# Kernel optimization log

Measured on AMD Instinct MI355X. Metric: run time of the kernel, lower is better.

## Reference

```python
"""Two layers of a conditioned hybrid decoder trunk (causal).

Each layer: macaron half-step SwiGLU FFN -> parallel token mixing (RG-LRU branch,
short gated-conv branch, multi-head latent attention branch, all fed by one combined
input projection, each mapped to D_MODEL, merged by per-channel sigmoid gates, then one
output projection) -> macaron half-step SwiGLU FFN. Every sub-layer is pre-RMSNorm with
adaLN shift/scale/gate from a per-sequence conditioning vector c. One final RMSNorm.

Inputs:  x (BATCH, SEQ, D_MODEL) f32, c (BATCH, D_MODEL) f32, positions (BATCH, SEQ) int32,
         per-layer parameters stacked on a leading DEPTH axis.
Output:  (BATCH, SEQ, D_MODEL).
"""
import jax, jax.numpy as jnp
from jax import lax

D_MODEL = 2048
BATCH = 8
SEQ = 2048
DEPTH = 2

LRU_WIDTH = 1024
LRU_BLOCKS = 8
LRU_BLOCK = LRU_WIDTH // LRU_BLOCKS
LRU_CONV = 4
LRU_C = 8.0
SC_WIDTH = 1024
SC_CONV = 3
N_HEADS = 16
QK_NOPE = 128
QK_ROPE = 64
V_HEAD = 128
KV_RANK = 512
ROPE_THETA = 10000.0
Q_BLOCK = 128
N_BRANCH = 3
D_FF = 5632
N_MOD = 9
EPS = 1e-6
IN_WIDTH = 2 * LRU_WIDTH + 3 * SC_WIDTH + N_HEADS * (QK_NOPE + QK_ROPE) + KV_RANK + QK_ROPE + N_BRANCH * D_MODEL


def _in_sizes():
    return (LRU_WIDTH, LRU_WIDTH, SC_WIDTH, SC_WIDTH, SC_WIDTH,
            N_HEADS * (QK_NOPE + QK_ROPE), KV_RANK, QK_ROPE, N_BRANCH * D_MODEL)


def _split_last(x, sizes):
    idx, acc = [], 0
    for s in sizes[:-1]:
        acc += s
        idx.append(acc)
    return jnp.split(x, idx, axis=-1)


def rmsnorm(x, g):
    xf = x.astype(jnp.float32)
    y = xf * lax.rsqrt(jnp.mean(xf * xf, axis=-1, keepdims=True) + EPS)
    return (y * g.astype(jnp.float32)).astype(x.dtype)


def modulate(h, shift, scale):
    return h * (1 + scale[:, None, :]) + shift[:, None, :]


def causal_depthwise_conv(x, w):
    K, C = w.shape
    return lax.conv_general_dilated(
        x, w[:, None, :].astype(x.dtype), window_strides=(1,), padding=[(K - 1, 0)],
        dimension_numbers=('NWC', 'WIO', 'NWC'), feature_group_count=C)


def swiglu(h, w13, w2):
    g, u = jnp.split(h @ w13, 2, axis=-1)
    return (jax.nn.silu(g) * u) @ w2


def rope_angles(positions):
    half = QK_ROPE // 2
    inv = ROPE_THETA ** (-jnp.arange(half, dtype=jnp.float32) / half)
    ang = positions.astype(jnp.float32)[..., None] * inv
    return jnp.cos(ang), jnp.sin(ang)


def apply_rope(x, cos, sin):
    x1, x2 = jnp.split(x.astype(jnp.float32), 2, axis=-1)
    return jnp.concatenate([x1 * cos - x2 * sin, x2 * cos + x1 * sin], axis=-1).astype(x.dtype)


def rg_lru(x, wa, ba, wx, bx, lam):
    B, S, _ = x.shape
    xb = x.reshape(B, S, LRU_BLOCKS, LRU_BLOCK)
    r = jax.nn.sigmoid(jnp.einsum('bsgi,gij->bsgj', xb, wa).reshape(B, S, LRU_WIDTH) + ba)
    i = jax.nn.sigmoid(jnp.einsum('bsgi,gij->bsgj', xb, wx).reshape(B, S, LRU_WIDTH) + bx)
    log_a = (-LRU_C * jax.nn.softplus(-lam.astype(jnp.float32))) * r.astype(jnp.float32)
    a = jnp.exp(log_a)
    b = jnp.sqrt(-jnp.expm1(2.0 * log_a)) * (i * x).astype(jnp.float32)

    def combine(left, right):
        a1, b1 = left
        a2, b2 = right
        return a1 * a2, a2 * b1 + b2

    _, h = lax.associative_scan(combine, (a, b), axis=1)
    return h.astype(x.dtype)


def mla_attention(q, kv_lat, k_pe, positions, kv_norm_g, w_ukv):
    B, S, _ = q.shape
    q = q.reshape(B, S, N_HEADS, QK_NOPE + QK_ROPE)
    q_nope, q_pe = q[..., :QK_NOPE], q[..., QK_NOPE:]
    cos, sin = rope_angles(positions)
    q_pe = apply_rope(q_pe, cos[:, :, None, :], sin[:, :, None, :])
    k_pe = apply_rope(k_pe, cos, sin)
    kv = (rmsnorm(kv_lat, kv_norm_g) @ w_ukv).reshape(B, S, N_HEADS, QK_NOPE + V_HEAD)
    k_nope, v = kv[..., :QK_NOPE], kv[..., QK_NOPE:]
    scale = (QK_NOPE + QK_ROPE) ** -0.5
    outs = []
    for blk in range(S // Q_BLOCK):
        q0 = blk * Q_BLOCK
        kend = q0 + Q_BLOCK
        s = (jnp.einsum('bqhd,bkhd->bhqk', q_nope[:, q0:kend], k_nope[:, :kend])
             + jnp.einsum('bqhr,bkr->bhqk', q_pe[:, q0:kend], k_pe[:, :kend]))
        s = s.astype(jnp.float32) * scale
        mask = jnp.arange(kend)[None, :] <= (q0 + jnp.arange(Q_BLOCK))[:, None]
        s = jnp.where(mask, s, -jnp.inf)
        p = jax.nn.softmax(s, axis=-1).astype(v.dtype)
        outs.append(jnp.einsum('bhqk,bkhd->bqhd', p, v[:, :kend]))
    return jnp.concatenate(outs, axis=1).reshape(B, S, N_HEADS * V_HEAD)


def hybrid_layer(x, mod, positions, norm_g, ffn_w13, ffn_w2, w_in, lru_conv_w, lru_conv_b,
                 lru_wa, lru_ba, lru_wx, lru_bx, lru_lambda, lru_out, sc_conv_w, sc_out,
                 mla_kv_norm_g, mla_w_ukv, mla_out, w_o):
    sh1, sc1, g1, shm, scm, gm, sh2, sc2, g2 = jnp.split(mod, N_MOD, axis=-1)
    B, S, _ = x.shape

    h = modulate(rmsnorm(x, norm_g[0]), sh1, sc1)
    x = x + 0.5 * g1[:, None, :] * swiglu(h, ffn_w13[0], ffn_w2[0])

    h = modulate(rmsnorm(x, norm_g[1]), shm, scm)
    (lru_x, lru_gate, sc_b, sc_c, sc_x, q, kv_lat, k_pe, gate_logits) = _split_last(h @ w_in, _in_sizes())

    xr = causal_depthwise_conv(lru_x, lru_conv_w) + lru_conv_b
    y_lru = (rg_lru(xr, lru_wa, lru_ba, lru_wx, lru_bx, lru_lambda) * jax.nn.gelu(lru_gate)) @ lru_out

    y_sc = (sc_b * causal_depthwise_conv(sc_c * sc_x, sc_conv_w)) @ sc_out

    y_mla = mla_attention(q, kv_lat, k_pe, positions, mla_kv_norm_g, mla_w_ukv) @ mla_out

    gates = jax.nn.sigmoid(gate_logits.reshape(B, S, N_BRANCH, D_MODEL))
    merged = gates[:, :, 0] * y_lru + gates[:, :, 1] * y_sc + gates[:, :, 2] * y_mla
    x = x + gm[:, None, :] * (merged @ w_o)

    h = modulate(rmsnorm(x, norm_g[2]), sh2, sc2)
    x = x + 0.5 * g2[:, None, :] * swiglu(h, ffn_w13[1], ffn_w2[1])
    return x


def _dense(key, shape, fan_in, gain=1.0):
    return jax.random.normal(key, shape, jnp.float32) * (gain * fan_in ** -0.5)


def setup_inputs(seed: int = 0) -> dict:
    key = jax.random.key(seed)
    ks = jax.random.split(key, 24)
    L = DEPTH
    x = jax.random.normal(ks[0], (BATCH, SEQ, D_MODEL), jnp.float32)
    c = jax.random.normal(ks[1], (BATCH, D_MODEL), jnp.float32)
    positions = jnp.broadcast_to(jnp.arange(SEQ, dtype=jnp.int32)[None, :], (BATCH, SEQ))
    ada_w = _dense(ks[2], (L, D_MODEL, N_MOD * D_MODEL), D_MODEL, 0.5)
    ada_b = 0.02 * jax.random.normal(ks[3], (L, N_MOD * D_MODEL), jnp.float32)
    norm_g = 1.0 + 0.1 * jax.random.normal(ks[4], (L, 3, D_MODEL), jnp.float32)
    ffn_w13 = _dense(ks[5], (L, 2, D_MODEL, 2 * D_FF), D_MODEL)
    ffn_w2 = _dense(ks[6], (L, 2, D_FF, D_MODEL), D_FF)
    w_in = _dense(ks[7], (L, D_MODEL, IN_WIDTH), D_MODEL)
    lru_conv_w = _dense(ks[8], (L, LRU_CONV, LRU_WIDTH), LRU_CONV)
    lru_conv_b = 0.02 * jax.random.normal(ks[9], (L, LRU_WIDTH), jnp.float32)
    lru_wa = _dense(ks[10], (L, LRU_BLOCKS, LRU_BLOCK, LRU_BLOCK), LRU_BLOCK)
    lru_ba = 0.02 * jax.random.normal(ks[11], (L, LRU_WIDTH), jnp.float32)
    lru_wx = _dense(ks[12], (L, LRU_BLOCKS, LRU_BLOCK, LRU_BLOCK), LRU_BLOCK)
    lru_bx = 0.02 * jax.random.normal(ks[13], (L, LRU_WIDTH), jnp.float32)
    u = jax.random.uniform(ks[14], (L, LRU_WIDTH), jnp.float32, 0.9, 0.999)
    a0 = u ** (1.0 / LRU_C)
    lru_lambda = jnp.log(a0) - jnp.log1p(-a0)
    lru_out = _dense(ks[15], (L, LRU_WIDTH, D_MODEL), LRU_WIDTH)
    sc_conv_w = _dense(ks[16], (L, SC_CONV, SC_WIDTH), SC_CONV)
    sc_out = _dense(ks[17], (L, SC_WIDTH, D_MODEL), SC_WIDTH)
    mla_kv_norm_g = 1.0 + 0.1 * jax.random.normal(ks[18], (L, KV_RANK), jnp.float32)
    mla_w_ukv = _dense(ks[19], (L, KV_RANK, N_HEADS * (QK_NOPE + V_HEAD)), KV_RANK)
    mla_out = _dense(ks[20], (L, N_HEADS * V_HEAD, D_MODEL), N_HEADS * V_HEAD)
    w_o = _dense(ks[21], (L, D_MODEL, D_MODEL), D_MODEL)
    final_norm_g = 1.0 + 0.1 * jax.random.normal(ks[22], (D_MODEL,), jnp.float32)
    return {"x": x, "c": c, "positions": positions, "ada_w": ada_w, "ada_b": ada_b,
            "norm_g": norm_g, "ffn_w13": ffn_w13, "ffn_w2": ffn_w2, "w_in": w_in,
            "lru_conv_w": lru_conv_w, "lru_conv_b": lru_conv_b, "lru_wa": lru_wa,
            "lru_ba": lru_ba, "lru_wx": lru_wx, "lru_bx": lru_bx, "lru_lambda": lru_lambda,
            "lru_out": lru_out, "sc_conv_w": sc_conv_w, "sc_out": sc_out,
            "mla_kv_norm_g": mla_kv_norm_g, "mla_w_ukv": mla_w_ukv, "mla_out": mla_out,
            "w_o": w_o, "final_norm_g": final_norm_g}


def reference(x, c, positions, ada_w, ada_b, norm_g, ffn_w13, ffn_w2, w_in, lru_conv_w,
              lru_conv_b, lru_wa, lru_ba, lru_wx, lru_bx, lru_lambda, lru_out, sc_conv_w,
              sc_out, mla_kv_norm_g, mla_w_ukv, mla_out, w_o, final_norm_g):
    c_act = jax.nn.silu(c)
    for l in range(DEPTH):
        mod = c_act @ ada_w[l] + ada_b[l]
        x = hybrid_layer(x, mod, positions, norm_g[l], ffn_w13[l], ffn_w2[l], w_in[l],
                         lru_conv_w[l], lru_conv_b[l], lru_wa[l], lru_ba[l], lru_wx[l],
                         lru_bx[l], lru_lambda[l], lru_out[l], sc_conv_w[l], sc_out[l],
                         mla_kv_norm_g[l], mla_w_ukv[l], mla_out[l], w_o[l])
    return rmsnorm(x, final_norm_g)
```

## Files before the change

kernel.hip:

```cpp
#include <hip/hip_runtime.h>
#include <cstdio>
#include <cstdint>
#define MK_N_LAUNCHES 1
#define G1_BF16 0
#define FP8_G4 3
#ifndef G1_BF16
#define G1_BF16 1
#endif
#ifndef GATES_U8
#define GATES_U8 1
#endif
namespace pg8 {
#define PG8_LAS __attribute__((address_space(3)))
typedef unsigned short bf16_t;
typedef short bf16x8 __attribute__((ext_vector_type(8)));
typedef float f32x4 __attribute__((ext_vector_type(4)));
typedef unsigned u32x4 __attribute__((ext_vector_type(4)));
typedef int v4i_t __attribute__((ext_vector_type(4)));
typedef int v8i_t __attribute__((ext_vector_type(8)));
constexpr int BM = 256, BK = 64, HALF = 128, HTB = HALF * BK * 2  , STAGE_BYTES = 8 * HTB, NXCD = 8, WGM = 8;

__host__ __device__ __forceinline__ int lds_byte(int r, int c) { const int st = (r >> 4) * 2 + (c >> 5), rr = r & 15, cc = c & 31, ob = rr * 64 + cc * 2; return st * 1024 + (ob ^ (((ob >> 9) & 1) << 5)); }
__host__ __device__ __forceinline__ void stage_rc(int b, int& R, int& C) { const int st = b / 1024, sb = b % 1024, swz = sb ^ (((sb >> 9) & 1) << 5); R = (st >> 1) * 16 + swz / 64; C = (st & 1) * 32 + (swz % 64) / 2; }
__host__ __device__ __forceinline__ int perm32(int rho) { const int n = rho >> 4, i = rho & 15; return 8 * (i >> 2) + 4 * n + (i & 3); }

template <class E> struct has_mid { static constexpr bool value = false; };
struct Unit { int pm, pn; };
struct Gemm { const bf16_t* A; const bf16_t* Bt; int M, N, K; int ld = 0; };
// ... 33 lines not shown
    __device__ __forceinline__ void operator()(f32x4 (&acc)[2][2][4][2], const Unit& u, int wr, int wc, int fr, int fq) const {
        float t = 0.f;
#pragma unroll
        for (int ai = 0; ai < 2; ++ai)
#pragma unroll
            for (int bj = 0; bj < 2; ++bj)
#pragma unroll
                for (int m = 0; m < 4; ++m)
#pragma unroll
                    for (int n = 0; n < 2; ++n) t += acc[ai][bj][m][n][0] + acc[ai][bj][m][n][3];
        if (t == 123456.75f) sink[0] = t; }
};
typedef unsigned long long ssq_t;
typedef int i32x4 __attribute__((ext_vector_type(4)));
__device__ __forceinline__ ssq_t ssq_enc(float t) { return (ssq_t)(t * 16777216.0f); }
__device__ __forceinline__ float ssq_dec(ssq_t v) { return (float)(unsigned)(v >> 32) * 256.0f + (float)(unsigned)v * (1.0f / 16777216.0f); }
__device__ __forceinline__ void ssq_add(ssq_t* p, float t) { atomicAdd(p, ssq_enc(t)); }
constexpr float CB_ENC = 1048576.0f, CB_DEC = 1.0f / 1048576.0f;
__device__ __forceinline__ f32x4 cb_ld4(const int* p) { return __builtin_convertvector(*(const i32x4*)p, f32x4) * CB_DEC; }
__device__ __forceinline__ float sat8(float x) { return __builtin_amdgcn_fmed3f(x, -448.0f, 448.0f); }
__device__ __forceinline__ u32x2 pack8_fp8(const f32x4 a, const f32x4 b) {
    unsigned w0 = 0, w1 = 0; w0 = __builtin_amdgcn_cvt_pk_fp8_f32(sat8(a[0]), sat8(a[1]), w0, false); w0 = __builtin_amdgcn_cvt_pk_fp8_f32(sat8(a[2]), sat8(a[3]), w0, true);
    w1 = __builtin_amdgcn_cvt_pk_fp8_f32(sat8(b[0]), sat8(b[1]), w1, false); w1 = __builtin_amdgcn_cvt_pk_fp8_f32(sat8(b[2]), sat8(b[3]), w1, true); return (u32x2){w0, w1}; }
constexpr float A8_CLIP = 6.0f;
__device__ __forceinline__ float a8_rms(ssq_t prev) { return __builtin_sqrtf(ssq_dec(prev) * (1.0f / 2048.0f) + 1e-20f); }
__device__ __forceinline__ float a8_scale(ssq_t prev) { return a8_rms(prev) * (A8_CLIP / 127.0f); }
__device__ __forceinline__ float a8_inv(ssq_t prev) { return (127.0f / A8_CLIP) * __builtin_amdgcn_rcpf(a8_rms(prev)); }
__device__ __forceinline__ unsigned pk4_i8(float a, float b, float c, float d) {
    unsigned w = 0u;
    w = __builtin_amdgcn_cvt_pk_u8_f32(__builtin_amdgcn_fmed3f(__builtin_rintf(a), -127.0f, 127.0f) + 128.0f, 0, w); w = __builtin_amdgcn_cvt_pk_u8_f32(__builtin_amdgcn_fmed3f(__builtin_rintf(b), -127.0f, 127.0f) + 128.0f, 1, w);
    w = __builtin_amdgcn_cvt_pk_u8_f32(__builtin_amdgcn_fmed3f(__builtin_rintf(c), -127.0f, 127.0f) + 128.0f, 2, w); w = __builtin_amdgcn_cvt_pk_u8_f32(__builtin_amdgcn_fmed3f(__builtin_rintf(d), -127.0f, 127.0f) + 128.0f, 3, w);
    return w ^ 0x80808080u; }
__device__ __forceinline__ u32x2 pack8_i8(const f32x4 a, const f32x4 b) { return (u32x2){pk4_i8(a[0], a[1], a[2], a[3]), pk4_i8(b[0], b[1], b[2], b[3])}; }
__device__ __forceinline__ f32x4 i2f(const f32x4 bits) { return __builtin_convertvector(__builtin_bit_cast(i32x4, bits), f32x4); }
constexpr float ACT8_SC = 8.0f;
template <bool TILED, bool O8 = false, bool I8IN = false> struct EpiSwiglu {
    static constexpr bool PERM = true, AFTER_DRAIN = false;
    bf16_t* O; int ldc; const ssq_t* ssq; const int* cb; int cbstride; float eps; float dsc; const ssq_t* ssqp; const float* wsc;
    __device__ __forceinline__ void operator()(f32x4 (&acc)[2][2][4][2], const Unit& u, int wr, int wc, int fr, int fq) const {
        const int row0 = u.pm * BM + wr * 64 + fr, lc = wc * 32 + 8 * fq, col0 = u.pn * HALF + lc;
        const int* cbp = cb + (size_t)(u.pm >> 3) * cbstride + u.pn * BM + lc;
        f32x4 cv[2][2];
#pragma unroll
        for (int bj = 0; bj < 2; ++bj)
#pragma unroll
            for (int n = 0; n < 2; ++n) cv[bj][n] = cb_ld4(cbp + bj * HALF + 4 * n);
#pragma unroll
// ... 546 lines not shown
constexpr int PPL = 9, N_PHASES = 3 + PPL * NL;
constexpr int CBW = 15104;
constexpr size_t MiB = 1u << 20;
constexpr size_t WS_CTL = 0, CTL_ZERO_BYTES = 4 * MiB;
constexpr size_t WS_SSQ = 12 * MiB + 768 * 1024;
constexpr size_t WS_SSQN = 12 * MiB;
constexpr size_t WS_WSC = 32768;
constexpr size_t WS_CB = 1 * MiB;
constexpr size_t WS_MOD = 4 * MiB;
constexpr size_t WS_COS = 6 * MiB, WS_SIN = 8 * MiB;
constexpr size_t WS_AGG = 10 * MiB;
constexpr size_t WS_WAX = 11 * MiB;
constexpr size_t WS_W = 16 * MiB, W_LAYER = 219 * MiB;
#ifndef FP8_Q
#define FP8_Q 1
#endif
#ifndef FP8_ALL
#define FP8_ALL 0
#endif
#ifndef FP8_DN
#define FP8_DN 15
#endif
constexpr bool fp8_dn(int l, int f) { return ((FP8_DN >> (2 * l + f)) & 1) != 0; }
#ifndef FP8_G4
#define FP8_G4 0
#endif
#ifndef G1_BF16
#define G1_BF16 1
#endif
constexpr int WIN_QF8 = FP8_Q, WINB_REAL = FP8_ALL ? 0 : (WIN_QF8 ? 5696 : 8768), WINB_PADEND = FP8_ALL ? 0 : (WIN_QF8 ? 5888 : 8960), WINB_ROWS = G1_BF16 ? 7936 : WINB_PADEND, WINF_ROWS = FP8_ALL ? 15104 : (WIN_QF8 ? (G1_BF16 ? 7168 : 9216) : 6144);
static_assert(!G1_BF16 || (FP8_Q && !FP8_ALL), "G1_BF16 needs the q + gates fp8 split");
constexpr size_t WO_WIN8 = FP8_ALL ? 132 * MiB : 168 * MiB;
constexpr size_t WO_W13 = 0, WO_W2 = 88 * MiB, WO_WIN = 132 * MiB, WO_WCAT = 191 * MiB  , WO_LRUO = WO_WCAT, WO_SCO = WO_WCAT + 1024 * 2, WO_MLAO = WO_WCAT + 2048 * 2, WO_UKV = 207 * MiB, WO_WO = 211 * MiB;
constexpr int YP = 4096;
constexpr size_t WS_HN = 456 * MiB;
constexpr size_t WS_LRUX = 520 * MiB, WS_LRUG = 552 * MiB, WS_SCB = 584 * MiB, WS_SCC = 616 * MiB, WS_SCX = 648 * MiB, WS_Q = 680 * MiB, WS_KVLAT = 776 * MiB, WS_GATES = 792 * MiB, WS_KPE = 984 * MiB;
constexpr size_t WS_ACT = 520 * MiB;
constexpr size_t WS_KN = 986 * MiB, WS_V = 1050 * MiB;
constexpr size_t WS_R = 456 * MiB, WS_GX = 488 * MiB;
constexpr size_t WS_YCAT = 1114 * MiB, WS_YLRU = WS_YCAT, WS_YSC = WS_YCAT + 1024 * 2, WS_ATT = WS_YCAT + 2048 * 2;
constexpr size_t WS_MERGED = 520 * MiB;
constexpr size_t WS_XH = 1242 * MiB;
constexpr size_t WS_A8 = 1306 * MiB;
constexpr size_t WS_END = 1338 * MiB;
static_assert(WS_W + NL * W_LAYER <= WS_HN && WS_ACT + (size_t)M * DFF * 2 <= WS_KN && WS_KPE + (size_t)M * 64 * 2 <= WS_KN && WS_YCAT + (size_t)M * YP * 2 <= WS_XH && WS_GX + (size_t)M * LW * 2 <= WS_LRUX && WS_XH + (size_t)M * D * 2 <= WS_A8 && WS_A8 + (size_t)M * D <= WS_END, "d_ws map");
static_assert(WS_SSQN + (size_t)NL * 3 * M * 8 <= WS_SSQ && WS_SSQ + (size_t)NL * M * 8 <= WS_W && WS_WAX + (size_t)NL * 2 * 8 * 16384 * 2 <= WS_SSQN && WS_CB + (size_t)NL * 3 * NB * CBW * 4 <= CTL_ZERO_BYTES && WS_MOD + (size_t)NL * NB * MODW * 4 <= WS_COS, "zeroed region map");
// ... 179 lines not shown
#pragma unroll
        for (int jj = 0; jj < 4; ++jj) { const int nn = (lane >> 3) + 8 * jj; const LAS unsigned* s = scr + (4 * c) * 33 + nn;
            v4u o; o.x = s[0]; o.y = s[33]; o.z = s[66]; o.w = s[99];
            *(GAS v4u*)(WT + (size_t)(dst_row0 + nn) * K + k0 + 8 * c) = o; }
    }
    LDS_WAIT(); asm volatile("" ::: "memory");
}
#ifndef W2_TILED
#define W2_TILED false
#endif
constexpr int TI_W13 = (D / 64) * (2 * DFF / 32), TI_W2 = (DFF / 64) * (D / 32), TI_WIN = (D / 64) * (INW / 32), TI_LRUO = (LW / 64) * (D / 32), TI_UKV = (KVR / 64) * (4096 / 32), TI_DD = (D / 64) * (D / 32), TI_WAX = 8 * 2 * 4;
constexpr int TH_W13 = TI_W13 / 4, TH_WIN = TI_WIN / 4, TH_LAYER = 2 * TH_W13 + TH_WIN;
constexpr int TL_LAYER = 2 * TI_W2 + 2 * TI_LRUO + TI_UKV + 2 * TI_DD + 2 * TI_WAX, TU_LAYER = TH_LAYER + TL_LAYER;
__device__ __forceinline__ void p0_weights(const Frame& F, int parts, bool dummy_cb = false) {
    LAS float* scr = (LAS float*)(F.lds + RING_OFF + F.wave * 16384);
    const int gw = F.vcu * NWAVES + F.wave, NGW = F.G * NWAVES;
    if (parts & 1)
    for (int it = gw; it < NL * TH_LAYER; it += NGW) {
        const int l = it / TH_LAYER; int r = it - l * TH_LAYER;
        GAS unsigned char* wl = F.ws + WS_W + (size_t)l * W_LAYER;
        const float* W; bf16* WT; int N, mode, site;
        if (r < 2 * TH_W13) { const int f = r / TH_W13; r -= f * TH_W13; W = in_ptr(I_W13) + (size_t)(l * 2 + f) * D * 2 * DFF; N = 2 * DFF; WT = (bf16*)(wl + WO_W13 + (size_t)f * 44 * MiB); mode = 1; site = f ? 2 : 0; }
        else { r -= 2 * TH_W13; W = in_ptr(I_WIN) + (size_t)l * D * INW; N = INW; WT = (bf16*)(wl + WO_WIN); mode = 2; site = 1; }
        bool f8 = (mode == 1) && (site == 2) && ((FP8_G4 >> l) & 1); int cbi;
        const int nblk = N / 32, kq = r / nblk, nb = r - kq * nblk, n0 = 32 * nb; int dst = n0;
        if (mode == 1) { const int bj = n0 >= DFF ? 1 : 0, j = n0 - bj * DFF; dst = 256 * (j >> 7) + 128 * bj + (j & 127); }
        else {
            if (FP8_ALL) { dst = n0 < 8704 ? n0 : (n0 < 8768 ? 14848 + (n0 - 8704) : 8704 + (n0 - 8768)); f8 = true; }
            else if (WIN_QF8) { if (n0 < 5120) dst = n0; else if (n0 < 8192) { dst = n0 - 5120; f8 = true; } else if (n0 < 8704) dst = 5120 + (n0 - 8192); else if (n0 < 8768) dst = 5632 + (n0 - 8704); else if (G1_BF16 && n0 >= 8768 + 2048 && n0 < 8768 + 4096) dst = WINB_PADEND + (n0 - 8768 - 2048); else if (G1_BF16 && n0 >= 8768 + 4096) { dst = 5120 + (n0 - 8768 - 4096); f8 = true; } else { dst = 3072 + (n0 - 8768); f8 = true; } }
            else { if (n0 < 8768) dst = n0; else { dst = n0 - 8768; f8 = true; } }
            if (f8) WT = (bf16*)(wl + WO_WIN8); }
        cbi = (mode == 2 && f8) ? WINB_ROWS + dst : dst;
        const float* shp = (const float*)(F.ws + WS_MOD) + (size_t)l * NB * MODW + (site == 0 ? 0 : site == 1 ? 6144 : 12288);
        p0_f32x16 cbacc;
#pragma unroll
        for (int r4 = 0; r4 < 16; ++r4) cbacc[r4] = 0.f;
        if (f8) {
#pragma unroll 1
            for (int j = 0; j < 4; ++j) transpose_item_cb<true>(W, D, N, WT, dst, 64 * (4 * kq + j), n0, (LAS unsigned*)scr, F.lane, shp, cbacc, ((const GAS float*)(F.ws + WS_WSC))[(l * 2 + (mode == 1 ? 1 : 0)) * 2 + 1]);
        } else {
#pragma unroll 1
            for (int j = 0; j < 4; ++j) transpose_item_cb<false>(W, D, N, WT, dst, 64 * (4 * kq + j), n0, (LAS unsigned*)scr, F.lane, shp, cbacc); }
        int* cbp = (int*)(F.ws + (dummy_cb ? WS_KN : WS_CB)) + (size_t)((l * 3 + site) * NB + 4 * (F.lane >> 5)) * CBW + cbi + (F.lane & 31);
#pragma unroll
        for (int r4 = 0; r4 < 4; ++r4) atomicAdd(cbp + (size_t)r4 * CBW, (int)__builtin_rintf(cbacc[r4] * pg8::CB_ENC));
    }
    if (parts & 2)
// ... 37 lines not shown
    for (int task = blockIdx.x; task < NL * (MODW / 64); task += F.G) {
        const int l = task / (MODW / 64), cg = task - l * (MODW / 64);
        const float* Wp = in_ptr(I_ADAW) + ((size_t)l * D + 256 * F.wave) * MODW + 64 * cg + F.lane;
        float acc[8];
#pragma unroll
        for (int b = 0; b < 8; ++b) acc[b] = 0.f;
#pragma unroll 4
        for (int k4 = 0; k4 < 256; k4 += 4) {
            const float w0 = Wp[(size_t)(k4 + 0) * MODW], w1 = Wp[(size_t)(k4 + 1) * MODW], w2 = Wp[(size_t)(k4 + 2) * MODW], w3 = Wp[(size_t)(k4 + 3) * MODW];
#pragma unroll
            for (int b = 0; b < 8; ++b) { const f32x4 s4 = *(const LAS f32x4*)(sc + b * D + 256 * F.wave + k4); acc[b] += (s4[0] * w0 + s4[1] * w1) + (s4[2] * w2 + s4[3] * w3); }
        }
#pragma unroll
        for (int b = 0; b < 8; ++b) red[(F.wave * 8 + b) * 64 + F.lane] = acc[b];
        __syncthreads();
        { const int b = F.wave; float s = 0.f;
#pragma unroll
          for (int w = 0; w < 8; ++w) s += red[(w * 8 + b) * 64 + F.lane];
          MOD[((size_t)l * NB + b) * MODW + 64 * cg + F.lane] = s + in_ptr(I_ADAB)[(size_t)l * MODW + 64 * cg + F.lane]; }
        __syncthreads();
    }
}
__device__ __forceinline__ unsigned pk2h(float lo, float hi) { return pg8::pk2_f16(lo, hi); }
__device__ __forceinline__ void operand0_phase(const Frame& F, const float* xin, const float* g, const float* scale, bf16* out, pg8::ssq_t* ssq, bf16* xh) {
    const int gw = F.vcu * NWAVES + F.wave, NGW = F.G * NWAVES, rpw = (M + NGW - 1) / NGW;
    const int r0 = gw * rpw, r1 = (r0 + rpw < M) ? r0 + rpw : M;
    int curb = -1; f32x4 gp[8];
    for (int row = r0; row < r1; ++row) {
        const int b = row >> 11;
        if (b != curb) { curb = b;
#pragma unroll
            for (int j = 0; j < 8; ++j) { const f32x4 g4 = ((const f32x4*)g)[F.lane + 64 * j]; const f32x4 s4 = ((const f32x4*)(scale + (size_t)b * MODW))[F.lane + 64 * j]; gp[j] = g4 * (s4 + 1.0f); } }
        const f32x4* xr = (const f32x4*)(xin + (size_t)row * D) + F.lane;
        f32x4 v[8]; float ss = 0.f;
#pragma unroll
        for (int j = 0; j < 8; ++j) { v[j] = xr[64 * j]; ss += (v[j][0] * v[j][0] + v[j][1] * v[j][1]) + (v[j][2] * v[j][2] + v[j][3] * v[j][3]); }
        ss = wave_sum(ss); if (F.lane == 0) ssq[row] = pg8::ssq_enc(ss);
        unsigned long long* o8 = (unsigned long long*)(out + (size_t)row * D) + F.lane; unsigned long long* h8 = (unsigned long long*)(xh + (size_t)row * D) + F.lane;
#pragma unroll
        for (int j = 0; j < 8; ++j) { const f32x4 o = v[j] * gp[j]; o8[64 * j] = (unsigned long long)pk2(o[0], o[1]) | ((unsigned long long)pk2(o[2], o[3]) << 32);
            h8[64 * j] = (unsigned long long)pk2h(v[j][0], v[j][1]) | ((unsigned long long)pk2h(v[j][2], v[j][3]) << 32); }
    }
}
__device__ __forceinline__ void final_norm_phase(const Frame& F, const bf16* xh, float* out, const float* g) {
    const int gw = F.vcu * NWAVES + F.wave, NGW = F.G * NWAVES;
    f32x4 g4[8];
#pragma unroll
    for (int j = 0; j < 8; ++j) g4[j] = ((const f32x4*)g)[F.lane + 64 * j];
    for (int row = gw; row < M; row += NGW) {
        const unsigned long long* xr = (const unsigned long long*)(xh + (size_t)row * D) + F.lane; f32x4* orow = (f32x4*)(out + (size_t)row * D) + F.lane;
        f32x4 v[8]; float ss = 0.f;
#pragma unroll
        for (int j = 0; j < 8; ++j) { const unsigned long long hv = xr[64 * j]; const unsigned w0 = (unsigned)hv, w1 = (unsigned)(hv >> 32); v[j] = (f32x4){pg8::h_lo(w0), pg8::h_hi(w0), pg8::h_lo(w1), pg8::h_hi(w1)};
            ss += (v[j][0] * v[j][0] + v[j][1] * v[j][1]) + (v[j][2] * v[j][2] + v[j][3] * v[j][3]); }
        const float rinv = 1.0f / sqrtf(wave_sum(ss) * (1.0f / D) + EPS);
#pragma unroll
        for (int j = 0; j < 8; ++j) orow[64 * j] = v[j] * rinv * g4[j];
    }
}
__device__ __forceinline__ float softplus_f(float z) {
    const float zn = z > 0.f ? -z : z; const float x = __expf(zn); const float u = 1.0f + x; const float l1p = (u == 1.0f) ? x : __logf(u) * (x / (u - 1.0f));
    return (z > 0.f ? z : 0.f) + l1p; }
__device__ __forceinline__ void lru_unit(const Frame& F, int l, int gck, int g) {
    LAS unsigned char* xr = F.lds + RING_OFF;
// ... 152 lines not shown
    for (int u = F.tid; u < (LDS_BYTES - LDSCTL_OFF) / 4; u += NWAVES * 64) ((LAS unsigned*)(F.lds + LDSCTL_OFF))[u] = 0u;
    __syncthreads();
    XcdBarrier bar; bar.bar = (unsigned*)(F.ctl + CW_BAR); bar.x = 0; bar.st = nullptr;
    if (MK_N_LAUNCHES == 1) bar = xcd_barrier_post((unsigned*)(F.ctl + CW_BAR), F.MISC + 8);
    const int lo = args.ph_lo, hi = args.ph_hi;
#define IN(k) (lo <= (k) && (k) < hi)
#define PHASE_FRAME() Frame P = F; { unsigned m1_ = ~0u; asm volatile("" : "+s"(m1_)); int t_ = F.wave * 64 + (int)__builtin_amdgcn_mbcnt_hi(m1_, __builtin_amdgcn_mbcnt_lo(m1_, 0u)); asm volatile("" : "+v"(t_)); P.tid = t_; P.lane = t_ & 63; P.out = (GAS float*)karg_ptr(24); P.ws = karg_ptr(25); }
#define SEAM(k) do { if (IN(k) && IN((k) + 1)) { if (MK_N_LAUNCHES == 1) { for (int rb_ = 0; rb_ < REP_BAR; ++rb_) { XcdBarrier b_ = bar; GAS unsigned* bp_ = (GAS unsigned*)bar.bar; asm volatile("" : "+s"(bp_)); b_.bar = (unsigned*)bp_; xcd_barrier(b_); } }     } } while (0)
#define HN ((bf16*)(P.ws + WS_HN))
#define XH ((bf16*)(P.ws + WS_XH))
#define A8 ((unsigned char*)(P.ws + WS_A8))
#define ACT ((bf16*)(P.ws + WS_ACT))
#define MERGED ((bf16*)(P.ws + WS_MERGED))
#define ring (F.lds + RING_OFF)
#define MODL(l_) ((const float*)(P.ws + WS_MOD) + (size_t)(l_) * NB * MODW)
#define NORMG(l_, s_) (in_ptr(I_NORMG) + ((size_t)(l_) * 3 + (s_)) * D)
#define SSQN(l_, s_) ((pg8::ssq_t*)(P.ws + WS_SSQN) + ((size_t)(l_) * 3 + (s_)) * M)
#define WSCP(l_, w_) ((const float*)(P.ws + WS_WSC) + ((size_t)(l_) * 2 + (w_)) * 2)
#define CBV(l_, s_) ((const int*)(P.ws + WS_CB) + ((size_t)(l_) * 3 + (s_)) * NB * CBW)

    if (EN(12) && IN(0)) { PHASE_FRAME(); p0_wscale(P); p0_mod(P); p0_weights(P, 2);
        for (int i = P.vcu * (NWAVES * 64) + P.tid; i < NL * 4 * M; i += P.G * (NWAVES * 64)) ((GAS pg8::ssq_t*)(P.ws + WS_SSQN))[i] = 0ull;
        SEAM(0); }
    if (EN(13) && IN(1)) { PHASE_FRAME(); if (P0P & 1) for (int rep_ = 0; rep_ < REP_PRO; ++rep_) { p0_weights(P, 1, rep_ + 1 < REP_PRO); __syncthreads(); } if (P0P & 2) operand0_phase(P, in_ptr(I_X), NORMG(0, 0), MODL(0) + 2048, HN, SSQN(0, 0), XH); SEAM(1); }

    for (int l = 0; l < NL; ++l) {
        const int pb = 2 + PPL * l;
#define wl (P.ws + WS_W + (size_t)l * W_LAYER)
#define mod MODL(l)
#define xin0 ((l == 0) ? in_ptr(I_X) : (const float*)P.out)
#define ssq ((pg8::ssq_t*)(P.ws + WS_SSQ) + (size_t)l * M)
#define UP_CALL(F8IN, O8, Wp, SITE) do { pg8::Gemm g{(F8IN) ? (const bf16*)A8 : (const bf16*)HN, (const bf16*)(Wp), M, 2 * DFF, (F8IN) ? D / 2 : D}; \
            pg8::EpiSwiglu<ACT_TILED, (O8), (F8IN)> E{ACT, DFF, SSQN(l, SITE), CBV(l, SITE), CBW, EPS, 1.0f, SSQN(l, (SITE) - 1 < 0 ? 0 : (SITE) - 1), WSCP(l, 1)};     \
            pg8::gemm_phase<pg8::EpiSwiglu<ACT_TILED, (O8), (F8IN)>, pg8::StaticOrder, true, true, false, false, false, false, (F8IN)>(ring, g, S, E, P.wave); } while (0)
        if (EN(0) && IN(pb + 0)) { PHASE_FRAME(); pg8::StaticOrder S; S.init(M, 2 * DFF, P.G, (int)blockIdx.x);
            constexpr bool o0 = fp8_dn(0, 0), o1 = fp8_dn(1, 0);
            if (o0 == o1) UP_CALL(false, o0, wl + WO_W13, 0); else if (l == 0) UP_CALL(false, o0, wl + WO_W13, 0); else UP_CALL(false, o1, wl + WO_W13, 0);
            SEAM(pb + 0); }
#define DN_SC(F8) ((F8) ? 1.0f / (64.0f * pg8::ACT8_SC) : 1.0f)
#define G2_CALL(F8) do { pg8::Gemm g{ACT, (const bf16*)(wl + WO_W2), M, D, (F8) ? DFF / 2 : DFF}; pg8::EpiResid<true, true> E{XH, mod + 4096, HN, NORMG(l, 1), mod + 8192, SSQN(l, 1), A8, MODW, 0.5f * DN_SC(F8), SSQN(l, 0)}; \
            pg8::gemm_phase<pg8::EpiResid<true, true>, pg8::PanelOrder, true, true, false, false, false, (F8)>(ring, g, S, E, P.wave); } while (0)
        if (EN(1) && IN(pb + 1)) { PHASE_FRAME(); pg8::PanelOrder S; S.init(P.G, (int)blockIdx.x);
            constexpr bool d0 = fp8_dn(0, 0), d1 = fp8_dn(1, 0);
            if (d0 == d1) G2_CALL(d0); else if (l == 0) G2_CALL(d0); else G2_CALL(d1);
            SEAM(pb + 1); }
        if (EN(2) && IN(pb + 2)) { PHASE_FRAME();
            if (G3P & 1) {
                pg8::Gemm g{(const bf16*)A8, (const bf16*)(wl + WO_WIN8), M, WINF_ROWS, D / 2}; pg8::StaticOrder S; S.init(M, WINF_ROWS, P.G, (int)blockIdx.x);
                pg8::EpiWin<(FP8_ALL ? 2 : 1), (bool)WIN_QF8> E{(bf16*)(P.ws + WS_LRUX), (bf16*)(P.ws + WS_LRUG), (bf16*)(P.ws + WS_SCB), (bf16*)(P.ws + WS_SCC), (bf16*)(P.ws + WS_SCX), (bf16*)(P.ws + WS_Q), (bf16*)(P.ws + WS_KVLAT), (bf16*)(P.ws + WS_GATES), (bf16*)(P.ws + WS_KPE), ssq, SSQN(l, 1), CBV(l, 1), CBW, EPS, SSQN(l, 0), WSCP(l, 0)};
                pg8::gemm_phase<pg8::EpiWin<(FP8_ALL ? 2 : 1), (bool)WIN_QF8>, pg8::StaticOrder, true, true, false, false, false, false, true>(ring, g, S, E, P.wave); }
            if ((G3P & 2) && !FP8_ALL) {
                pg8::Gemm g{HN, (const bf16*)(wl + WO_WIN), M, WINB_ROWS, D}; pg8::StaticOrder S; S.init(M, WINB_ROWS, P.G, (int)blockIdx.x);
                pg8::EpiWin<0, (bool)WIN_QF8> E{(bf16*)(P.ws + WS_LRUX), (bf16*)(P.ws + WS_LRUG), (bf16*)(P.ws + WS_SCB), (bf16*)(P.ws + WS_SCC), (bf16*)(P.ws + WS_SCX), (bf16*)(P.ws + WS_Q), (bf16*)(P.ws + WS_KVLAT), (bf16*)(P.ws + WS_GATES), (bf16*)(P.ws + WS_KPE), ssq, SSQN(l, 1), CBV(l, 1), CBW, EPS, nullptr, nullptr};
                pg8::gemm_phase<pg8::EpiWin<0, (bool)WIN_QF8>, pg8::StaticOrder, true, true>(ring, g, S, E, P.wave); }
            SEAM(pb + 2); }
        if (EN(3) && IN(pb + 3)) { PHASE_FRAME();
            for (int u = P.vcu; u < 128 * 8; u += P.G) lru_unit(P, l, u >> 3, u & 7);
            sc_phase(P, l);
            rope_phase(P);
            { pg8::Gemm g{(const bf16*)(P.ws + WS_KVLAT), (const bf16*)(wl + WO_UKV), M, 4096, KVR}; pg8::StaticOrder S; S.init(M, 4096, P.G, (int)blockIdx.x);
// ... 7 lines not shown
#pragma unroll 1
                for (int i = 0; i < 4; ++i) { const int base = 2 * s + (i >> 1), qb = (i & 1) ? 7 - base : base;
                    att::attn_unit(bh >> 4, bh & 15, qb, (const bf16*)(P.ws + WS_Q), (const bf16*)(P.ws + WS_KN), (const bf16*)(P.ws + WS_KPE), (const bf16*)(P.ws + WS_V), (bf16*)(P.ws + WS_ATT), (LAS char*)ring, P.wave); } }
            __syncthreads();
            SEAM(pb + 4);
        }
        if (EN(5) && IN(pb + 5)) { PHASE_FRAME();
            pg8::PanelOrder S; S.init(P.G, (int)blockIdx.x); const bf16* GT = (const bf16*)(P.ws + WS_GATES);
#ifndef MERGE3
#define MERGE3 1
#endif
            if (MERGE3) { pg8::Gemm g{(const bf16*)(P.ws + WS_YCAT), (const bf16*)(wl + WO_WCAT), M, D, YP}; pg8::EpiMerge3 E{MERGED, (const unsigned char*)GT, 6144}; static_assert(GATES_U8 && MERGE3, "the u8 gate store is read by the fused merge GEMM only"); pg8::gemm_phase<pg8::EpiMerge3, pg8::PanelOrder, true, true>(ring, g, S, E, P.wave); }
            else {
            { pg8::Gemm g{(const bf16*)(P.ws + WS_YLRU), (const bf16*)(wl + WO_LRUO), M, D, LW, YP}; pg8::EpiMerge<true> E{MERGED, GT, 6144}; pg8::gemm_phase<pg8::EpiMerge<true>, pg8::PanelOrder, true, true>(ring, g, S, E, P.wave); }
            { pg8::Gemm g{(const bf16*)(P.ws + WS_YSC), (const bf16*)(wl + WO_SCO), M, D, LW, YP}; pg8::EpiMerge<false> E{MERGED, GT + 2048, 6144}; pg8::gemm_phase<pg8::EpiMerge<false>, pg8::PanelOrder, true, true>(ring, g, S, E, P.wave); }
            { pg8::Gemm g{(const bf16*)(P.ws + WS_ATT), (const bf16*)(wl + WO_MLAO), M, D, D, YP}; pg8::EpiMerge<false> E{MERGED, GT + 4096, 6144}; pg8::gemm_phase<pg8::EpiMerge<false>, pg8::PanelOrder, true, true>(ring, g, S, E, P.wave); }
            }
            SEAM(pb + 5);
        }
        if (EN(6) && IN(pb + 6)) { PHASE_FRAME(); pg8::Gemm g{MERGED, (const bf16*)(wl + WO_WO), M, D, D}; pg8::PanelOrder S; S.init(P.G, (int)blockIdx.x);
            pg8::EpiResid<true, (FP8_G4 != 0)> E{XH, mod + 10240, HN, NORMG(l, 2), mod + 14336, SSQN(l, 2), A8, MODW, 1.0f, SSQN(l, 1)}; pg8::gemm_phase<pg8::EpiResid<true, (FP8_G4 != 0)>, pg8::PanelOrder, true, true>(ring, g, S, E, P.wave); SEAM(pb + 6); }
        if (EN(7) && IN(pb + 7)) { PHASE_FRAME(); pg8::StaticOrder S; S.init(M, 2 * DFF, P.G, (int)blockIdx.x);
            constexpr bool u0 = (FP8_G4 & 1) != 0, u1 = (FP8_G4 & 2) != 0, o0 = fp8_dn(0, 1), o1 = fp8_dn(1, 1);
            if (u0 == u1 && o0 == o1) UP_CALL(u0, o0, wl + WO_W13 + 44 * MiB, 2); else if (l == 0) UP_CALL(u0, o0, wl + WO_W13 + 44 * MiB, 2); else UP_CALL(u1, o1, wl + WO_W13 + 44 * MiB, 2);
            SEAM(pb + 7); }
        if (EN(8) && IN(pb + 8)) { PHASE_FRAME(); pg8::PanelOrder S; S.init(P.G, (int)blockIdx.x); static_assert(NL == 2, "per-layer fp8 flags are written out for two layers");
            if (l + 1 < NL) { constexpr bool f8 = fp8_dn(0, 1); pg8::Gemm g{ACT, (const bf16*)(wl + WO_W2 + 22 * MiB), M, D, f8 ? DFF / 2 : DFF};
                pg8::EpiResid<true> E{XH, mod + 16384, HN, NORMG(l + 1, 0), MODL(l + 1) + 2048, SSQN(l + 1, 0), nullptr, MODW, 0.5f * DN_SC(f8), nullptr}; pg8::gemm_phase<pg8::EpiResid<true>, pg8::PanelOrder, true, true, false, false, false, f8>(ring, g, S, E, P.wave); }
            else { constexpr bool f8 = fp8_dn(1, 1); pg8::Gemm g{ACT, (const bf16*)(wl + WO_W2 + 22 * MiB), M, D, f8 ? DFF / 2 : DFF};
                if (REP_G5 > 1) { pg8::EpiNull E0{(float*)(P.ws + WS_AGG)}; pg8::gemm_phase<pg8::EpiNull, pg8::PanelOrder, true, true, false, false, false, f8>(ring, g, S, E0, P.wave); }
                pg8::EpiResid<false> E{XH, mod + 16384, nullptr, nullptr, nullptr, nullptr, nullptr, MODW, 0.5f * DN_SC(f8), nullptr}; pg8::gemm_phase<pg8::EpiResid<false>, pg8::PanelOrder, true, true, false, false, false, f8>(ring, g, S, E, P.wave); }
            SEAM(pb + 8); }
    }
    if (EN(14) && IN(N_PHASES - 1)) { PHASE_FRAME(); final_norm_phase(P, XH, (float*)P.out, in_ptr(I_FING)); }
#undef IN
#undef SEAM
#undef HN
#undef XH
#undef A8
#undef ACT
#undef MERGED
#undef ring
#undef wl
#undef mod
#undef xin0
#undef ssq
}

extern "C" void kernel_launch(void* const* d_in, const int* in_sizes, int n_in, void* d_out, int out_size, void* d_ws, size_t ws_size, hipStream_t stream) {
    static int grid = 0;
    if (grid == 0) {
// ... 23 lines not shown
```

Measured before the change: 6.225 ms.

## Quantize first FFN up-projection input to int8 and adjust fp8 down flags

Extends the 8-bit activation path to the first macaron FFN up-projection (site 0) in both layers. The operand prologue and the previous layer's final residual epilogue now also emit an 8-bit quantized copy of the normalized activations, and the first-FFN weights are packed in 8-bit form so the up GEMM can run on the low-precision MMA path with half the K bytes. It also turns off the fp8 down-projection for layer 0's first FFN (FP8_DN 15->14) and widens the quantization clip from 6 to 7 to limit accuracy loss. The trade-off is more quantization error and an extra store of the quantized activations.

```diff
diff --git a/kernel.hip b/kernel.hip
--- a/kernel.hip
+++ b/kernel.hip
@@ -4,6 +4,9 @@
 #define MK_N_LAUNCHES 1
 #define G1_BF16 0
 #define FP8_G4 3
+#define FP8_G1 3
+#define FP8_DN 14
+#define A8_CLIP_V 7.0f
 #ifndef G1_BF16
 #define G1_BF16 1
 #endif
@@ -83,7 +86,10 @@
 __device__ __forceinline__ u32x2 pack8_fp8(const f32x4 a, const f32x4 b) {
     unsigned w0 = 0, w1 = 0; w0 = __builtin_amdgcn_cvt_pk_fp8_f32(sat8(a[0]), sat8(a[1]), w0, false); w0 = __builtin_amdgcn_cvt_pk_fp8_f32(sat8(a[2]), sat8(a[3]), w0, true);
     w1 = __builtin_amdgcn_cvt_pk_fp8_f32(sat8(b[0]), sat8(b[1]), w1, false); w1 = __builtin_amdgcn_cvt_pk_fp8_f32(sat8(b[2]), sat8(b[3]), w1, true); return (u32x2){w0, w1}; }
-constexpr float A8_CLIP = 6.0f;
+#ifndef A8_CLIP_V
+#define A8_CLIP_V 6.0f
+#endif
+constexpr float A8_CLIP = A8_CLIP_V;
 __device__ __forceinline__ float a8_rms(ssq_t prev) { return __builtin_sqrtf(ssq_dec(prev) * (1.0f / 2048.0f) + 1e-20f); }
 __device__ __forceinline__ float a8_scale(ssq_t prev) { return a8_rms(prev) * (A8_CLIP / 127.0f); }
 __device__ __forceinline__ float a8_inv(ssq_t prev) { return (127.0f / A8_CLIP) * __builtin_amdgcn_rcpf(a8_rms(prev)); }
@@ -676,6 +682,9 @@
 #define FP8_DN 15
 #endif
 constexpr bool fp8_dn(int l, int f) { return ((FP8_DN >> (2 * l + f)) & 1) != 0; }
+#ifndef FP8_G1
+#define FP8_G1 0
+#endif
 #ifndef FP8_G4
 #define FP8_G4 0
 #endif
@@ -901,7 +910,7 @@
         const float* W; bf16* WT; int N, mode, site;
         if (r < 2 * TH_W13) { const int f = r / TH_W13; r -= f * TH_W13; W = in_ptr(I_W13) + (size_t)(l * 2 + f) * D * 2 * DFF; N = 2 * DFF; WT = (bf16*)(wl + WO_W13 + (size_t)f * 44 * MiB); mode = 1; site = f ? 2 : 0; }
         else { r -= 2 * TH_W13; W = in_ptr(I_WIN) + (size_t)l * D * INW; N = INW; WT = (bf16*)(wl + WO_WIN); mode = 2; site = 1; }
-        bool f8 = (mode == 1) && (site == 2) && ((FP8_G4 >> l) & 1); int cbi;
+        bool f8 = (mode == 1) && ((site == 2 && ((FP8_G4 >> l) & 1)) || (site == 0 && ((FP8_G1 >> l) & 1))); int cbi;
         const int nblk = N / 32, kq = r / nblk, nb = r - kq * nblk, n0 = 32 * nb; int dst = n0;
         if (mode == 1) { const int bj = n0 >= DFF ? 1 : 0, j = n0 - bj * DFF; dst = 256 * (j >> 7) + 128 * bj + (j & 127); }
         else {
@@ -985,7 +994,7 @@
     }
 }
 __device__ __forceinline__ unsigned pk2h(float lo, float hi) { return pg8::pk2_f16(lo, hi); }
-__device__ __forceinline__ void operand0_phase(const Frame& F, const float* xin, const float* g, const float* scale, bf16* out, pg8::ssq_t* ssq, bf16* xh) {
+__device__ __forceinline__ void operand0_phase(const Frame& F, const float* xin, const float* g, const float* scale, bf16* out, pg8::ssq_t* ssq, bf16* xh, unsigned char* a8) {
     const int gw = F.vcu * NWAVES + F.wave, NGW = F.G * NWAVES, rpw = (M + NGW - 1) / NGW;
     const int r0 = gw * rpw, r1 = (r0 + rpw < M) ? r0 + rpw : M;
     int curb = -1; f32x4 gp[8];
@@ -999,10 +1008,12 @@
 #pragma unroll
         for (int j = 0; j < 8; ++j) { v[j] = xr[64 * j]; ss += (v[j][0] * v[j][0] + v[j][1] * v[j][1]) + (v[j][2] * v[j][2] + v[j][3] * v[j][3]); }
         ss = wave_sum(ss); if (F.lane == 0) ssq[row] = pg8::ssq_enc(ss);
+        const float qs = pg8::a8_inv(pg8::ssq_enc(ss));
         unsigned long long* o8 = (unsigned long long*)(out + (size_t)row * D) + F.lane; unsigned long long* h8 = (unsigned long long*)(xh + (size_t)row * D) + F.lane;
 #pragma unroll
         for (int j = 0; j < 8; ++j) { const f32x4 o = v[j] * gp[j]; o8[64 * j] = (unsigned long long)pk2(o[0], o[1]) | ((unsigned long long)pk2(o[2], o[3]) << 32);
-            h8[64 * j] = (unsigned long long)pk2h(v[j][0], v[j][1]) | ((unsigned long long)pk2h(v[j][2], v[j][3]) << 32); }
+            h8[64 * j] = (unsigned long long)pk2h(v[j][0], v[j][1]) | ((unsigned long long)pk2h(v[j][2], v[j][3]) << 32);
+            if (a8) ((GAS unsigned*)(a8 + (size_t)row * D))[F.lane + 64 * j] = pg8::pk4_i8(o[0] * qs, o[1] * qs, o[2] * qs, o[3] * qs); }
     }
 }
 __device__ __forceinline__ void final_norm_phase(const Frame& F, const bf16* xh, float* out, const float* g) {
@@ -1201,7 +1212,7 @@
     if (EN(12) && IN(0)) { PHASE_FRAME(); p0_wscale(P); p0_mod(P); p0_weights(P, 2);
         for (int i = P.vcu * (NWAVES * 64) + P.tid; i < NL * 4 * M; i += P.G * (NWAVES * 64)) ((GAS pg8::ssq_t*)(P.ws + WS_SSQN))[i] = 0ull;
         SEAM(0); }
-    if (EN(13) && IN(1)) { PHASE_FRAME(); if (P0P & 1) for (int rep_ = 0; rep_ < REP_PRO; ++rep_) { p0_weights(P, 1, rep_ + 1 < REP_PRO); __syncthreads(); } if (P0P & 2) operand0_phase(P, in_ptr(I_X), NORMG(0, 0), MODL(0) + 2048, HN, SSQN(0, 0), XH); SEAM(1); }
+    if (EN(13) && IN(1)) { PHASE_FRAME(); if (P0P & 1) for (int rep_ = 0; rep_ < REP_PRO; ++rep_) { p0_weights(P, 1, rep_ + 1 < REP_PRO); __syncthreads(); } if (P0P & 2) operand0_phase(P, in_ptr(I_X), NORMG(0, 0), MODL(0) + 2048, HN, SSQN(0, 0), XH, (FP8_G1 & 1) ? A8 : nullptr); SEAM(1); }
 
     for (int l = 0; l < NL; ++l) {
         const int pb = 2 + PPL * l;
@@ -1209,12 +1220,13 @@
 #define mod MODL(l)
 #define xin0 ((l == 0) ? in_ptr(I_X) : (const float*)P.out)
 #define ssq ((pg8::ssq_t*)(P.ws + WS_SSQ) + (size_t)l * M)
-#define UP_CALL(F8IN, O8, Wp, SITE) do { pg8::Gemm g{(F8IN) ? (const bf16*)A8 : (const bf16*)HN, (const bf16*)(Wp), M, 2 * DFF, (F8IN) ? D / 2 : D}; \
-            pg8::EpiSwiglu<ACT_TILED, (O8), (F8IN)> E{ACT, DFF, SSQN(l, SITE), CBV(l, SITE), CBW, EPS, 1.0f, SSQN(l, (SITE) - 1 < 0 ? 0 : (SITE) - 1), WSCP(l, 1)};     \
+#define UP_CALL(F8IN, O8, Wp, SITE, SSQP) do { pg8::Gemm g{(F8IN) ? (const bf16*)A8 : (const bf16*)HN, (const bf16*)(Wp), M, 2 * DFF, (F8IN) ? D / 2 : D}; \
+            pg8::EpiSwiglu<ACT_TILED, (O8), (F8IN)> E{ACT, DFF, SSQN(l, SITE), CBV(l, SITE), CBW, EPS, 1.0f, (SSQP), WSCP(l, 1)};     \
             pg8::gemm_phase<pg8::EpiSwiglu<ACT_TILED, (O8), (F8IN)>, pg8::StaticOrder, true, true, false, false, false, false, (F8IN)>(ring, g, S, E, P.wave); } while (0)
         if (EN(0) && IN(pb + 0)) { PHASE_FRAME(); pg8::StaticOrder S; S.init(M, 2 * DFF, P.G, (int)blockIdx.x);
             constexpr bool o0 = fp8_dn(0, 0), o1 = fp8_dn(1, 0);
-            if (o0 == o1) UP_CALL(false, o0, wl + WO_W13, 0); else if (l == 0) UP_CALL(false, o0, wl + WO_W13, 0); else UP_CALL(false, o1, wl + WO_W13, 0);
+            constexpr bool i0 = (FP8_G1 & 1) != 0, i1 = (FP8_G1 & 2) != 0;
+            if (l == 0) UP_CALL(i0, o0, wl + WO_W13, 0, SSQN(0, 0)); else UP_CALL(i1, o1, wl + WO_W13, 0, SSQN(0, 2));
             SEAM(pb + 0); }
 #define DN_SC(F8) ((F8) ? 1.0f / (64.0f * pg8::ACT8_SC) : 1.0f)
 #define G2_CALL(F8) do { pg8::Gemm g{ACT, (const bf16*)(wl + WO_W2), M, D, (F8) ? DFF / 2 : DFF}; pg8::EpiResid<true, true> E{XH, mod + 4096, HN, NORMG(l, 1), mod + 8192, SSQN(l, 1), A8, MODW, 0.5f * DN_SC(F8), SSQN(l, 0)}; \
@@ -1268,11 +1280,11 @@
             pg8::EpiResid<true, (FP8_G4 != 0)> E{XH, mod + 10240, HN, NORMG(l, 2), mod + 14336, SSQN(l, 2), A8, MODW, 1.0f, SSQN(l, 1)}; pg8::gemm_phase<pg8::EpiResid<true, (FP8_G4 != 0)>, pg8::PanelOrder, true, true>(ring, g, S, E, P.wave); SEAM(pb + 6); }
         if (EN(7) && IN(pb + 7)) { PHASE_FRAME(); pg8::StaticOrder S; S.init(M, 2 * DFF, P.G, (int)blockIdx.x);
             constexpr bool u0 = (FP8_G4 & 1) != 0, u1 = (FP8_G4 & 2) != 0, o0 = fp8_dn(0, 1), o1 = fp8_dn(1, 1);
-            if (u0 == u1 && o0 == o1) UP_CALL(u0, o0, wl + WO_W13 + 44 * MiB, 2); else if (l == 0) UP_CALL(u0, o0, wl + WO_W13 + 44 * MiB, 2); else UP_CALL(u1, o1, wl + WO_W13 + 44 * MiB, 2);
+            if (u0 == u1 && o0 == o1) UP_CALL(u0, o0, wl + WO_W13 + 44 * MiB, 2, SSQN(l, 1)); else if (l == 0) UP_CALL(u0, o0, wl + WO_W13 + 44 * MiB, 2, SSQN(l, 1)); else UP_CALL(u1, o1, wl + WO_W13 + 44 * MiB, 2, SSQN(l, 1));
             SEAM(pb + 7); }
         if (EN(8) && IN(pb + 8)) { PHASE_FRAME(); pg8::PanelOrder S; S.init(P.G, (int)blockIdx.x); static_assert(NL == 2, "per-layer fp8 flags are written out for two layers");
             if (l + 1 < NL) { constexpr bool f8 = fp8_dn(0, 1); pg8::Gemm g{ACT, (const bf16*)(wl + WO_W2 + 22 * MiB), M, D, f8 ? DFF / 2 : DFF};
-                pg8::EpiResid<true> E{XH, mod + 16384, HN, NORMG(l + 1, 0), MODL(l + 1) + 2048, SSQN(l + 1, 0), nullptr, MODW, 0.5f * DN_SC(f8), nullptr}; pg8::gemm_phase<pg8::EpiResid<true>, pg8::PanelOrder, true, true, false, false, false, f8>(ring, g, S, E, P.wave); }
+                constexpr bool e8 = (FP8_G1 & 2) != 0; pg8::EpiResid<true, e8> E{XH, mod + 16384, HN, NORMG(l + 1, 0), MODL(l + 1) + 2048, SSQN(l + 1, 0), A8, MODW, 0.5f * DN_SC(f8), SSQN(l, 2)}; pg8::gemm_phase<pg8::EpiResid<true, e8>, pg8::PanelOrder, true, true, false, false, false, f8>(ring, g, S, E, P.wave); }
             else { constexpr bool f8 = fp8_dn(1, 1); pg8::Gemm g{ACT, (const bf16*)(wl + WO_W2 + 22 * MiB), M, D, f8 ? DFF / 2 : DFF};
                 if (REP_G5 > 1) { pg8::EpiNull E0{(float*)(P.ws + WS_AGG)}; pg8::gemm_phase<pg8::EpiNull, pg8::PanelOrder, true, true, false, false, false, f8>(ring, g, S, E0, P.wave); }
                 pg8::EpiResid<false> E{XH, mod + 16384, nullptr, nullptr, nullptr, nullptr, nullptr, MODW, 0.5f * DN_SC(f8), nullptr}; pg8::gemm_phase<pg8::EpiResid<false>, pg8::PanelOrder, true, true, false, false, false, f8>(ring, g, S, E, P.wave); }
```

Measured after the change: 5.883 ms. -5.5%, faster.
